# Kernel tuning notes

Hardware: AMD Instinct MI355X
Metric: run time of the kernel (lower is better)

The kernel has to match this reference:

```python
"""One inference step of a Hymba-style hybrid decoder layer stack (DEPTH layers) serving two request groups
with the same weights.

Every layer: x += W_out( concat[ HGRN2 head group , differential-attention head group ] ) with both groups
reading ONE combined input projection of RMSNorm(x); then x += SwiGLU(RMSNorm(x)); final RMSNorm.

Inputs:
  x_prompt   (BATCH, SEQ, D_MODEL)          new sequences, positions 0..SEQ-1
  x_sample   (DEC_BATCH, DEC_SEQ, D_MODEL)  new tokens at positions PAST_LEN..PAST_LEN+DEC_SEQ-1
  cache_k    (DEPTH, N_PHYS, PAGE_SIZE, A_HEADS, 2, A_DK)  paged differential-attention keys (two maps)
  cache_v    (DEPTH, N_PHYS, PAGE_SIZE, A_HEADS, A_DV)     paged values
  state_hgrn (DEPTH, DEC_BATCH, R_HEADS, R_DK, R_DV)       HGRN2 recurrent matrix state
  page_table (DEC_BATCH, N_PAGES) int32, N_PAGES = PAST_LEN // PAGE_SIZE
  weights (see setup_inputs)
Output tuple:
  (y_prompt  (BATCH, SEQ, D_MODEL),
   y_sample  (DEC_BATCH, DEC_SEQ, D_MODEL),
   k_prompt  (DEPTH, BATCH, SEQ, A_HEADS, 2, A_DK),
   v_prompt  (DEPTH, BATCH, SEQ, A_HEADS, A_DV),
   s_prompt  (DEPTH, BATCH, R_HEADS, R_DK, R_DV),
   k_sample  (DEPTH, DEC_BATCH, DEC_SEQ, A_HEADS, 2, A_DK),
   v_sample  (DEPTH, DEC_BATCH, DEC_SEQ, A_HEADS, A_DV),
   s_sample  (DEPTH, DEC_BATCH, R_HEADS, R_DK, R_DV))
"""
import math
import jax, jax.numpy as jnp
from jax import lax
import numpy as np

D_MODEL = 1024
BATCH = 2
SEQ = 8192
DEPTH = 1
DEC_BATCH = 128
DEC_SEQ = 1
PAST_LEN = 2048
PAGE_SIZE = 128

MIX_WIDTH = D_MODEL
R_WIDTH = MIX_WIDTH // 2
A_WIDTH = MIX_WIDTH - R_WIDTH
R_EXPAND = 128
R_HEADS = R_WIDTH // R_EXPAND
R_DK = R_EXPAND
R_DV = R_WIDTH // R_HEADS
A_HEADS = 4
A_DV = A_WIDTH // A_HEADS
A_DK = A_DV // 2
D_FF = -(-8 * D_MODEL // (3 * 256)) * 256
CHUNK = 64
Q_BLOCK = 128
EPS = 1e-6
PROJ_SIZES = (R_HEADS * R_DK, R_HEADS * R_DK, R_WIDTH, R_WIDTH,
              2 * A_HEADS * A_DK, 2 * A_HEADS * A_DK, A_WIDTH)
D_IN = sum(PROJ_SIZES)


def rmsnorm(x, g):
    xf = x.astype(jnp.float32)
    y = xf * lax.rsqrt(jnp.mean(xf * xf, axis=-1, keepdims=True) + EPS)
    return (y * g.astype(jnp.float32)).astype(x.dtype)


def project(h, w_in_l, lb_l):
    """Combined input projection; columns partitioned among all head groups."""
    B, T, _ = h.shape
    p = jnp.einsum('btd,de->bte', h, w_in_l)
    offs = np.cumsum(PROJ_SIZES)[:-1].tolist()
    rq, rf, ri, rg, aq, ak, av = jnp.split(p, offs, axis=-1)
    f = lb_l + (1.0 - lb_l) * jax.nn.sigmoid(rf.astype(jnp.float32))
    logf = jnp.log(f).reshape(B, T, R_HEADS, R_DK)
    rk = (1.0 - f).reshape(B, T, R_HEADS, R_DK)
    rq = jax.nn.silu(rq.astype(jnp.float32)).reshape(B, T, R_HEADS, R_DK)
    rv = ri.astype(jnp.float32).reshape(B, T, R_HEADS, R_DV)
    aq = aq.reshape(B, T, A_HEADS, 2, A_DK)
    ak = ak.reshape(B, T, A_HEADS, 2, A_DK)
    av = av.reshape(B, T, A_HEADS, A_DV)
    return rq, rk, rv, logf, rg, aq, ak, av


def hgrn_chunked(q, k, v, logf, s0):
    """Chunkwise exact form of S_t = diag(f_t) S_{t-1} + k_t v_t^T, o_t = S_t^T q_t.
    q,k,logf: (B,T,H,DK) f32; v: (B,T,H,DV); s0: (B,H,DK,DV)."""
    B, T, H, DK = q.shape
    DV = v.shape[-1]
    n = T // CHUNK

    def to_chunks(a):
        return a.reshape(B, n, CHUNK, H, a.shape[-1]).transpose(1, 0, 3, 2, 4)

    causal = jnp.tril(jnp.ones((CHUNK, CHUNK), dtype=bool))[:, :, None]

    def step(S, blk):
        qb, kb, vb, gb = blk
        b = jnp.cumsum(gb, axis=2)
        o_inter = jnp.einsum('bhtk,bhkv->bhtv', qb * jnp.exp(b), S)
        rel = b[:, :, :, None, :] - b[:, :, None, :, :]
        decay = jnp.exp(jnp.where(causal, rel, -jnp.inf))
        A = jnp.einsum('bhtk,bhsk,bhtsk->bhts', qb, kb, decay)
        o = o_inter + jnp.einsum('bhts,bhsv->bhtv', A, vb)
        b_last = b[:, :, -1:, :]
        S_new = jnp.exp(b_last[:, :, 0, :])[..., None] * S + jnp.einsum(
            'bhsk,bhsv->bhkv', kb * jnp.exp(b_last - b), vb)
        return S_new, o

    S_fin, o = lax.scan(step, s0, (to_chunks(q), to_chunks(k), to_chunks(v), to_chunks(logf)))
    o = o.transpose(1, 0, 3, 2, 4).reshape(B, T, H, DV)
    return o, S_fin


def hgrn_recurrent(q, k, v, logf, s0):
    """Per-token form of the same recurrence, continuing from carried state s0."""
    def step(S, xs):
        qt, kt, vt, gt = xs
        S = jnp.exp(gt)[..., None] * S + kt[..., None] * vt[..., None, :]
        return S, jnp.einsum('bhk,bhkv->bhv', qt, S)

    S_fin, o = lax.scan(step, s0, (q.swapaxes(0, 1), k.swapaxes(0, 1),
                                   v.swapaxes(0, 1), logf.swapaxes(0, 1)))
    return o.swapaxes(0, 1), S_fin


def diff_attend(q, k, v, q_pos, lam, lam_init, subln_l):
    """Differential attention (NoPE). q (B,Q,H,2,DK), k (B,K,H,2,DK), v (B,K,H,DV); key j at position j."""
    s = jnp.einsum('bqhmd,bkhmd->bhmqk', q.astype(jnp.float32), k.astype(jnp.float32)) * (A_DK ** -0.5)
    mask = jnp.arange(k.shape[1])[None, :] <= q_pos[:, None]
    p = jax.nn.softmax(jnp.where(mask, s, -jnp.inf), axis=-1)
    attn = p[:, :, 0] - lam * p[:, :, 1]
    o = jnp.einsum('bhqk,bkhv->bqhv', attn, v.astype(jnp.float32))
    return rmsnorm(o, subln_l) * (1.0 - lam_init)


def diff_prompt(aq, ak, av, lam, lam_init, subln_l):
    B, T = aq.shape[:2]
    nb = T // Q_BLOCK
    qb = aq.reshape(B, nb, Q_BLOCK, A_HEADS, 2, A_DK).transpose(1, 0, 2, 3, 4, 5)
    pos = jnp.arange(T).reshape(nb, Q_BLOCK)
    o = lax.map(lambda a: diff_attend(a[0], ak, av, a[1], lam, lam_init, subln_l), (qb, pos))
    return o.transpose(1, 0, 2, 3, 4).reshape(B, T, A_HEADS, A_DV)


def diff_sample(aq, ak, av, cache_k_l, cache_v_l, page_table, lam, lam_init, subln_l):
    DB, T = aq.shape[:2]
    past = page_table.shape[1] * PAGE_SIZE
    k_past = cache_k_l[page_table].reshape(DB, past, A_HEADS, 2, A_DK)
    v_past = cache_v_l[page_table].reshape(DB, past, A_HEADS, A_DV)
    k = jnp.concatenate([k_past.astype(ak.dtype), ak], axis=1)
    v = jnp.concatenate([v_past.astype(av.dtype), av], axis=1)
    q_pos = past + jnp.arange(T)
    return diff_attend(aq, k, v, q_pos, lam, lam_init, subln_l)


def merge(o_r, g, o_a, r_gnorm_l, w_out_l, dtype):
    B, T = o_r.shape[:2]
    o_r = rmsnorm(o_r, r_gnorm_l) * jax.nn.silu(g.astype(jnp.float32)).reshape(B, T, R_HEADS, R_DV)
    o = jnp.concatenate([o_r.reshape(B, T, R_WIDTH), o_a.reshape(B, T, A_WIDTH)], axis=-1).astype(dtype)
    return jnp.einsum('bte,ed->btd', o, w_out_l)


def swiglu(h, wg, wu, wd):
    return jnp.einsum('btf,fd->btd', jax.nn.silu(jnp.einsum('btd,df->btf', h, wg)) * jnp.einsum('btd,df->btf', h, wu), wd)


def setup_inputs(seed: int = 0) -> dict:
    key = jax.random.key(seed)
    ks = jax.random.split(key, 24)
    n_pages = PAST_LEN // PAGE_SIZE
    n_phys = (DEC_BATCH * n_pages * 5) // 4
    f32 = jnp.float32
    nrm = lambda k, shape, s: jax.random.normal(k, shape, f32) * s
    x_prompt = nrm(ks[0], (BATCH, SEQ, D_MODEL), 1.0)
    x_sample = nrm(ks[1], (DEC_BATCH, DEC_SEQ, D_MODEL), 1.0)
    cache_k = nrm(ks[2], (DEPTH, n_phys, PAGE_SIZE, A_HEADS, 2, A_DK), 1.0)
    cache_v = nrm(ks[3], (DEPTH, n_phys, PAGE_SIZE, A_HEADS, A_DV), 1.0)
    state_hgrn = nrm(ks[4], (DEPTH, DEC_BATCH, R_HEADS, R_DK, R_DV), 0.5)
    page_table = jax.random.permutation(ks[5], n_phys)[:DEC_BATCH * n_pages].reshape(DEC_BATCH, n_pages).astype(jnp.int32)
    return {
        "x_prompt": x_prompt,
        "x_sample": x_sample,
        "cache_k": cache_k,
        "cache_v": cache_v,
        "state_hgrn": state_hgrn,
        "page_table": page_table,
        "w_in": nrm(ks[6], (DEPTH, D_MODEL, D_IN), D_MODEL ** -0.5),
        "w_out": nrm(ks[7], (DEPTH, MIX_WIDTH, D_MODEL), MIX_WIDTH ** -0.5),
        "lb_param": nrm(ks[8], (DEPTH + 1, R_HEADS * R_DK), 0.1),
        "r_gnorm": 1.0 + nrm(ks[9], (DEPTH, R_DV), 0.02),
        "lam_q1": nrm(ks[10], (DEPTH, A_DK), 0.1),
        "lam_k1": nrm(ks[11], (DEPTH, A_DK), 0.1),
        "lam_q2": nrm(ks[12], (DEPTH, A_DK), 0.1),
        "lam_k2": nrm(ks[13], (DEPTH, A_DK), 0.1),
        "a_subln": 1.0 + nrm(ks[14], (DEPTH, A_DV), 0.02),
        "norm_mix": 1.0 + nrm(ks[15], (DEPTH, D_MODEL), 0.02),
        "norm_ffn": 1.0 + nrm(ks[16], (DEPTH, D_MODEL), 0.02),
        "w_gate": nrm(ks[17], (DEPTH, D_MODEL, D_FF), D_MODEL ** -0.5),
        "w_up": nrm(ks[18], (DEPTH, D_MODEL, D_FF), D_MODEL ** -0.5),
        "w_down": nrm(ks[19], (DEPTH, D_FF, D_MODEL), D_FF ** -0.5),
        "norm_final": 1.0 + nrm(ks[20], (D_MODEL,), 0.02),
    }


def reference(x_prompt, x_sample, cache_k, cache_v, state_hgrn, page_table, w_in, w_out, lb_param,
              r_gnorm, lam_q1, lam_k1, lam_q2, lam_k2, a_subln, norm_mix, norm_ffn, w_gate, w_up,
              w_down, norm_final):
    hp, hs = x_prompt, x_sample
    B = x_prompt.shape[0]
    lb_all = jnp.cumsum(jax.nn.softmax(lb_param.astype(jnp.float32), axis=0), axis=0)
    kp, vp, sp, kss, vss, sss = [], [], [], [], [], []
    for l in range(DEPTH):
        lam_init = 0.8 - 0.6 * math.exp(-0.3 * l)
        lam = (jnp.exp(jnp.sum(lam_q1[l].astype(jnp.float32) * lam_k1[l].astype(jnp.float32)))
               - jnp.exp(jnp.sum(lam_q2[l].astype(jnp.float32) * lam_k2[l].astype(jnp.float32))) + lam_init)
        rq, rk, rv, logf, rg, aq, ak, av = project(rmsnorm(hp, norm_mix[l]), w_in[l], lb_all[l])
        s0 = jnp.zeros((B, R_HEADS, R_DK, R_DV), jnp.float32)
        o_r, s_new = hgrn_chunked(rq, rk, rv, logf, s0)
        o_a = diff_prompt(aq, ak, av, lam, lam_init, a_subln[l])
        hp = hp + merge(o_r, rg, o_a, r_gnorm[l], w_out[l], hp.dtype)
        hp = hp + swiglu(rmsnorm(hp, norm_ffn[l]), w_gate[l], w_up[l], w_down[l])
        kp.append(ak); vp.append(av); sp.append(s_new)
        rq, rk, rv, logf, rg, aq, ak, av = project(rmsnorm(hs, norm_mix[l]), w_in[l], lb_all[l])
        o_r, s_new = hgrn_recurrent(rq, rk, rv, logf, state_hgrn[l].astype(jnp.float32))
        o_a = diff_sample(aq, ak, av, cache_k[l], cache_v[l], page_table, lam, lam_init, a_subln[l])
        hs = hs + merge(o_r, rg, o_a, r_gnorm[l], w_out[l], hs.dtype)
        hs = hs + swiglu(rmsnorm(hs, norm_ffn[l]), w_gate[l], w_up[l], w_down[l])
        kss.append(ak); vss.append(av); sss.append(s_new)
    y_prompt = rmsnorm(hp, norm_final)
    y_sample = rmsnorm(hs, norm_final)
    k_prompt = jnp.stack(kp)
    v_prompt = jnp.stack(vp)
    s_prompt = jnp.stack(sp)
    k_sample = jnp.stack(kss)
    v_sample = jnp.stack(vss)
    s_sample = jnp.stack(sss)
    return (y_prompt, y_sample, k_prompt, v_prompt, s_prompt, k_sample, v_sample, s_sample)
```

## Files before the change

kernel.hip:

```cpp
#include <hip/hip_runtime.h>
#include <hip/hip_bf16.h>
#include <cstdio>
#include <cstdint>

constexpr int DM = 1024, NBATCH = 2, SEQ = 8192, MP = NBATCH * SEQ, MS = 128, MT = MP + MS;
constexpr int DIN = 3584, DFF = 2816, NGU = 2 * DFF;
constexpr int NPAGES = 16, PAGE = 128;
constexpr int CH = 64, NCH = SEQ / CH, NHU = NBATCH * 4 * NCH;
constexpr float EPS = 1e-6f;
constexpr float LOG2E = 1.4426950408889634f, LN2 = 0.6931471805599453f;
constexpr float LAM_INIT = 0.2f;

#define GAS __attribute__((address_space(1)))
#define LAS __attribute__((address_space(3)))
typedef unsigned short bf16;
typedef unsigned v4u __attribute__((ext_vector_type(4)));
typedef unsigned v2u __attribute__((ext_vector_type(2)));
typedef float f32x4 __attribute__((ext_vector_type(4)));
typedef float f32x16 __attribute__((ext_vector_type(16)));
typedef short bf16x8 __attribute__((ext_vector_type(8)));
typedef GAS unsigned gu32;
#define RLX_AGENT __ATOMIC_RELAXED, __HIP_MEMORY_SCOPE_AGENT
#define LDS_WAIT() asm volatile("s_waitcnt lgkmcnt(0)" ::: "memory")
#define VM_WAIT() asm volatile("s_waitcnt vmcnt(0)" ::: "memory")
// ... 565 lines not shown

template <int MODE>
__device__ __forceinline__ void p0_transpose_item(const float* W, int K, int N, bf16* WT, const float* kscale, float* scr, int item, int lane) {
    const int nblk = N / 32, kb = item / nblk, nb = item % nblk, k0 = 64 * kb, n0 = 32 * nb;
#pragma unroll 8
    for (int i = 0; i < 32; ++i) { const int kk = 2 * i + (lane >> 5); float w = W[(size_t)(k0 + kk) * N + n0 + (lane & 31)]; if (kscale) w *= kscale[k0 + kk]; scr[kk * 33 + (lane & 31)] = w; }
    LDS_WAIT(); asm volatile("" ::: "memory");
    const int c = lane & 7;
#pragma unroll
    for (int j = 0; j < 4; ++j) { const int n = (lane >> 3) + 8 * j; const float* s = scr + (8 * c) * 33 + n;
        v4u o; o.x = pk2(s[0 * 33], s[1 * 33]); o.y = pk2(s[2 * 33], s[3 * 33]); o.z = pk2(s[4 * 33], s[5 * 33]); o.w = pk2(s[6 * 33], s[7 * 33]);
        const int gn = n0 + n; const int drow = MODE == 0 ? gn : ((gn >> 2) * 8 + (gn & 3) + (MODE == 2 ? 4 : 0));
        *(v4u*)(WT + (size_t)drow * K + k0 + 8 * c) = o; }
    LDS_WAIT(); asm volatile("" ::: "memory");
}
__device__ __forceinline__ void rms_row_to_bf16(const float* xrow, const float* gain, bf16* orow, int lane) {
    const f32x4* xr = (const f32x4*)xrow + lane; const f32x4* gr = (const f32x4*)gain + lane;
    f32x4 v[4]; float s = 0.f;
#pragma unroll
    for (int j = 0; j < 4; ++j) { v[j] = xr[64 * j]; s += (v[j].x * v[j].x + v[j].y * v[j].y) + (v[j].z * v[j].z + v[j].w * v[j].w); }
    const float rstd = __builtin_amdgcn_rsqf(wave_sum(s) * (1.f / DM) + EPS);
    unsigned long long* o8 = (unsigned long long*)orow + lane;
#pragma unroll
    for (int j = 0; j < 4; ++j) { const f32x4 g = gr[64 * j]; o8[64 * j] = (unsigned long long)pk2(v[j].x * rstd * g.x, v[j].y * rstd * g.y) | ((unsigned long long)pk2(v[j].z * rstd * g.z, v[j].w * rstd * g.w) << 32); }
}
__device__ __forceinline__ void rms_row_inplace(float* xrow, const float* gain, int lane) {
    f32x4* xr = (f32x4*)xrow + lane; const f32x4* gr = (const f32x4*)gain + lane;
    f32x4 v[4]; float s = 0.f;
#pragma unroll
    for (int j = 0; j < 4; ++j) { v[j] = xr[64 * j]; s += (v[j].x * v[j].x + v[j].y * v[j].y) + (v[j].z * v[j].z + v[j].w * v[j].w); }
    const float rstd = __builtin_amdgcn_rsqf(wave_sum(s) * (1.f / DM) + EPS);
#pragma unroll
    for (int j = 0; j < 4; ++j) { const f32x4 g = gr[64 * j]; xr[64 * j] = v[j] * rstd * g; }
}

template <int KDIM>
__device__ __forceinline__ f32x4 mini_tile(const bf16* A, const bf16* Brow, int wave, int lane) {
    const bf16* ap = A + (size_t)(16 * wave + (lane & 15)) * KDIM + 8 * (lane >> 4);
    const bf16* bp = Brow + 8 * (lane >> 4);
    f32x4 acc = {0.f, 0.f, 0.f, 0.f};
#pragma unroll 8
    for (int k0 = 0; k0 < KDIM; k0 += 32) {
        const bf16x8 a = *(const bf16x8*)(ap + k0), b = *(const bf16x8*)(bp + k0);
        acc = __builtin_amdgcn_mfma_f32_16x16x32_bf16(a, b, acc, 0, 0, 0);
    }
    return acc;
}

namespace hg {
constexpr int QT_OFF = 0, KT_OFF = 64 * 272, KTT_OFF = KT_OFF + 64 * 272, VT_OFF = KTT_OFF + 128 * 144, AM_OFF = VT_OFF + 128 * 144, SEG_OFF = AM_OFF + 64 * 144, SCL_OFF = SEG_OFF + 2048;
__device__ __forceinline__ void h1_unit(unsigned char* lds, int u, const bf16* QS, const float* G, const bf16* VR, bf16* QBg, float* KVT, float* DEC, float* OI, int tid, int wave, int lane) {
    const int bh = u >> 7, c = u & 127, b = bh >> 2, h = bh & 3, row0 = b * SEQ + c * CH, colb = h * 128;
    const int col = tid & 127, seg = tid >> 7;
    unsigned char* QT = lds + QT_OFF; unsigned char* KT = lds + KT_OFF; unsigned char* KTT = lds + KTT_OFF; unsigned char* VT = lds + VT_OFF; unsigned char* AM = lds + AM_OFF;
    float* SEG = (float*)(lds + SEG_OFF); float* SCL = (float*)(lds + SCL_OFF);
    float cs[16]; unsigned short qs[16], vv[16];
    { const size_t base = (size_t)(row0 + seg * 16) * 512 + colb + col;
#pragma unroll
      for (int j = 0; j < 16; ++j) { cs[j] = G[base + (size_t)j * 512]; qs[j] = QS[base + (size_t)j * 512]; vv[j] = VR[base + (size_t)j * 512]; } }
    float gk[16];
#pragma unroll
    for (int j = 0; j < 16; ++j) gk[j] = 1.0f - fexp(cs[j]);
#pragma unroll
    for (int j = 1; j < 16; ++j) cs[j] += cs[j - 1];
    SEG[seg * 128 + col] = cs[15];
    __syncthreads();
    const float t0 = SEG[col], t1 = SEG[128 + col], t2 = SEG[256 + col], t3 = SEG[384 + col];
    const float pre = (seg > 0 ? t0 : 0.f) + (seg > 1 ? t1 : 0.f) + (seg > 2 ? t2 : 0.f);
    const float bref = t0 + t1, blast = (t0 + t1) + (t2 + t3);
    if (seg == 0) { DEC[(size_t)u * 128 + col] = fexp(blast); SCL[col] = fexp(blast - bref); }
    unsigned ktp[8], vtp[8];
#pragma unroll
    for (int j = 0; j < 16; j += 2) {
        float kt2[2];
#pragma unroll
        for (int e = 0; e < 2; ++e) { const int jj = j + e; const float bb = cs[jj] + pre, qv = bf2f(qs[jj]);
            const float qt = qv * fexp(bb - bref), kt = gk[jj] * fexp(bref - bb), qb = qv * fexp(bb);
            const int row = seg * 16 + jj;
            *(unsigned short*)(QT + row * 272 + col * 2) = (unsigned short)f2bf(qt);
            *(unsigned short*)(KT + row * 272 + col * 2) = (unsigned short)f2bf(kt);
            QBg[(size_t)(row0 + row) * 512 + colb + col] = (unsigned short)f2bf(qb);
            kt2[e] = kt; }
        ktp[j >> 1] = pk2(kt2[0], kt2[1]); vtp[j >> 1] = (unsigned)vv[j] | ((unsigned)vv[j + 1] << 16);
    }
    *(v4u*)(KTT + col * 144 + seg * 32) = (v4u){ktp[0], ktp[1], ktp[2], ktp[3]}; *(v4u*)(KTT + col * 144 + seg * 32 + 16) = (v4u){ktp[4], ktp[5], ktp[6], ktp[7]};
    *(v4u*)(VT + col * 144 + seg * 32) = (v4u){vtp[0], vtp[1], vtp[2], vtp[3]}; *(v4u*)(VT + col * 144 + seg * 32 + 16) = (v4u){vtp[4], vtp[5], vtp[6], vtp[7]};
    __syncthreads();
    const int r = lane & 31, hh = lane >> 5;
#pragma unroll
    for (int tt = 0; tt < 2; ++tt) { const int vi = wave >> 1, ki = (wave & 1) * 2 + tt;
        const f32x16 acc = mm32(VT + vi * 32 * 144, 144, KTT + ki * 32 * 144, 144, 4, r, hh);
        const int k = ki * 32 + r; const float sc = SCL[k];
#pragma unroll
        for (int i = 0; i < 16; ++i) { const int v = vi * 32 + crow32(i, hh); KVT[((size_t)u * 128 + v) * 128 + k] = acc[i] * sc; } }
    if (wave < 4) { const int ti = wave >> 1, si = wave & 1;
        const f32x16 acc = mm32(QT + ti * 32 * 272, 272, KT + si * 32 * 272, 272, 8, r, hh);
        const int s = si * 32 + r;
#pragma unroll
        for (int i = 0; i < 16; ++i) { const int t = ti * 32 + crow32(i, hh); *(unsigned short*)(AM + t * 144 + s * 2) = (unsigned short)f2bf(s <= t ? acc[i] : 0.f); } }
    __syncthreads();
    { const int ti = wave >> 2, vi = wave & 3;
        const f32x16 acc = mm32(AM + ti * 32 * 144, 144, VT + vi * 32 * 144, 144, 4, r, hh);
        const int v = vi * 32 + r;
#pragma unroll
        for (int i = 0; i < 16; ++i) { const int t = ti * 32 + crow32(i, hh); OI[(size_t)(row0 + t) * 512 + colb + v] = acc[i]; } }
    __syncthreads();
}
__device__ __forceinline__ void h2_scan(int idx, const float* KVT, const float* DEC, bf16* ST, float* sout) {
    const int bh = idx >> 14, vk = idx & 16383, k = idx & 127, v = (idx >> 7) & 127;
    const float* kv = KVT + (size_t)bh * 128 * 16384 + vk; const float* dc = DEC + (size_t)bh * 128 * 128 + k; bf16* st = ST + (size_t)bh * 128 * 16384 + vk;
    float s = 0.f;
    for (int c0 = 0; c0 < NCH; c0 += 8) {
        float a[8], d[8];
#pragma unroll
        for (int j = 0; j < 8; ++j) { a[j] = kv[(size_t)(c0 + j) * 16384]; d[j] = dc[(c0 + j) * 128]; }
#pragma unroll
        for (int j = 0; j < 8; ++j) { st[(size_t)(c0 + j) * 16384] = (unsigned short)f2bf(s); s = d[j] * s + a[j]; }
    }
    sout[((size_t)bh * 128 + k) * 128 + v] = s;
}
constexpr int QBL_OFF = 0, STL_OFF = 64 * 272, RS_OFF = STL_OFF + 128 * 272;
__device__ __forceinline__ void h3_unit(unsigned char* lds, int u, const bf16* QBg, const bf16* ST, const float* OI, const bf16* GS, const float* rgn, bf16* MRG, int tid, int wave, int lane) {
    const int bh = u >> 7, c = u & 127, b = bh >> 2, h = bh & 3, row0 = b * SEQ + c * CH, colb = h * 128;
    unsigned char* QBL = lds + QBL_OFF; unsigned char* STL = lds + STL_OFF; float* RS = (float*)(lds + RS_OFF);
#pragma unroll
    for (int i = 0; i < 2; ++i) { const int q = tid + 512 * i, row = q >> 4, c16 = q & 15;
        *(v4u*)(QBL + row * 272 + c16 * 16) = *(const v4u*)(QBg + (size_t)(row0 + row) * 512 + colb + c16 * 8); }
#pragma unroll
    for (int i = 0; i < 4; ++i) { const int q = tid + 512 * i, v = q >> 4, c16 = q & 15;
        *(v4u*)(STL + v * 272 + c16 * 16) = *(const v4u*)(ST + ((size_t)u * 128 + v) * 128 + c16 * 8); }
    __syncthreads();
    const int r = lane & 31, hh = lane >> 5, ti = wave >> 2, vi = wave & 3, v = vi * 32 + r;
    const f32x16 acc = mm32(QBL + ti * 32 * 272, 272, STL + vi * 32 * 272, 272, 8, r, hh);
    float o[16];
#pragma unroll
    for (int i = 0; i < 16; ++i) { const int t = ti * 32 + crow32(i, hh); o[i] = acc[i] + OI[(size_t)(row0 + t) * 512 + colb + v];
        float ss = o[i] * o[i];
#pragma unroll
        for (int ofs = 1; ofs < 32; ofs <<= 1) ss += __shfl_xor(ss, ofs);
        if (r == 0) RS[t * 4 + vi] = ss; }
    __syncthreads();
    const float gn = rgn[v];
#pragma unroll
    for (int i = 0; i < 16; ++i) { const int t = ti * 32 + crow32(i, hh);
        const f32x4 p = *(const f32x4*)(RS + t * 4); const float rstd = __builtin_amdgcn_rsqf(((p[0] + p[1]) + (p[2] + p[3])) * (1.0f / 128.0f) + EPS);
        const float gs = bf2f(GS[(size_t)(row0 + t) * 512 + colb + v]);
        MRG[(size_t)(row0 + t) * 1024 + colb + v] = (unsigned short)f2bf(o[i] * rstd * gn * gs); }
    __syncthreads();
}
}

namespace dec {
constexpr int WML_OFF = 0, WO_OFF = 1024, LDS_BYTES = WO_OFF + 8 * 2 * 512 * 4;
__device__ __forceinline__ void partial_unit(unsigned char* lds, int unit, const float* cache_k, const float* cache_v, const int* ptab, const float* PSs, float* PARTML, float* PARTO, int tid, int wave, int lane) {
    const int i = unit >> 4, page = ptab[unit];
    const float* Kp = cache_k + (size_t)page * 65536 + (size_t)(wave * 16) * 512 + 8 * lane;
    const float* Vp = cache_v + (size_t)page * 65536 + (size_t)(wave * 16) * 512 + 8 * lane;
    float* WML = (float*)(lds + WML_OFF); float* WO = (float*)(lds + WO_OFF);
    float q[8];
    { const f32x4 q0 = *(const f32x4*)(PSs + (size_t)i * DIN + 2048 + 8 * lane), q1 = *(const f32x4*)(PSs + (size_t)i * DIN + 2048 + 8 * lane + 4);
#pragma unroll
      for (int e = 0; e < 4; ++e) { q[e] = q0[e] * (0.125f * LOG2E); q[4 + e] = q1[e] * (0.125f * LOG2E); } }
    float s[16];
#define NTL(p) __builtin_nontemporal_load((const f32x4*)(p))
    f32x4 ka[8], kb[8], kc[8], kd[8];
#pragma unroll
    for (int kk = 0; kk < 8; ++kk) { ka[kk] = NTL(Kp + (size_t)kk * 512); kb[kk] = NTL(Kp + (size_t)kk * 512 + 4); }
#pragma unroll
    for (int kk = 0; kk < 8; ++kk) { kc[kk] = NTL(Kp + (size_t)(8 + kk) * 512); kd[kk] = NTL(Kp + (size_t)(8 + kk) * 512 + 4); }
#pragma unroll
    for (int kk = 0; kk < 8; ++kk) {
        float d = (ka[kk][0] * q[0] + ka[kk][1] * q[1]) + (ka[kk][2] * q[2] + ka[kk][3] * q[3]) + (kb[kk][0] * q[4] + kb[kk][1] * q[5]) + (kb[kk][2] * q[6] + kb[kk][3] * q[7]);
        d += __shfl_xor(d, 1); d += __shfl_xor(d, 2); d += __shfl_xor(d, 4);
        s[kk] = d; }
#pragma unroll
    for (int kk = 0; kk < 8; ++kk) { ka[kk] = NTL(Vp + (size_t)kk * 512); kb[kk] = NTL(Vp + (size_t)kk * 512 + 4); }
#pragma unroll
    for (int kk = 0; kk < 8; ++kk) {
        float d = (kc[kk][0] * q[0] + kc[kk][1] * q[1]) + (kc[kk][2] * q[2] + kc[kk][3] * q[3]) + (kd[kk][0] * q[4] + kd[kk][1] * q[5]) + (kd[kk][2] * q[6] + kd[kk][3] * q[7]);
        d += __shfl_xor(d, 1); d += __shfl_xor(d, 2); d += __shfl_xor(d, 4);
        s[8 + kk] = d; }
#pragma unroll
    for (int kk = 0; kk < 8; ++kk) { kc[kk] = NTL(Vp + (size_t)(8 + kk) * 512); kd[kk] = NTL(Vp + (size_t)(8 + kk) * 512 + 4); }
    float mw = s[0];
#pragma unroll
    for (int k = 1; k < 16; ++k) mw = fmaxf(mw, s[k]);
    float lw = 0.f;
#pragma unroll
    for (int k = 0; k < 16; ++k) { s[k] = __builtin_amdgcn_exp2f(s[k] - mw); lw += s[k]; }
    float o0[8], o1[8];
#pragma unroll
    for (int e = 0; e < 8; ++e) { o0[e] = 0.f; o1[e] = 0.f; }
    const int src0 = lane & 48, src1 = (lane & 48) + 8;
#pragma unroll
    for (int kk = 0; kk < 8; ++kk) { const float p0 = __shfl(s[kk], src0), p1 = __shfl(s[kk], src1);
#pragma unroll
        for (int e = 0; e < 4; ++e) { o0[e] += p0 * ka[kk][e]; o0[4 + e] += p0 * kb[kk][e]; o1[e] += p1 * ka[kk][e]; o1[4 + e] += p1 * kb[kk][e]; } }
#pragma unroll
    for (int kk = 0; kk < 8; ++kk) { const float p0 = __shfl(s[8 + kk], src0), p1 = __shfl(s[8 + kk], src1);
#pragma unroll
        for (int e = 0; e < 4; ++e) { o0[e] += p0 * kc[kk][e]; o0[4 + e] += p0 * kd[kk][e]; o1[e] += p1 * kc[kk][e]; o1[4 + e] += p1 * kd[kk][e]; } }
#undef NTL
    if ((lane & 7) == 0) { WML[(wave * 8 + (lane >> 3)) * 2] = mw; WML[(wave * 8 + (lane >> 3)) * 2 + 1] = lw; }
    { float* w0 = WO + (wave * 2 + 0) * 512 + 8 * lane; float* w1 = WO + (wave * 2 + 1) * 512 + 8 * lane;
      *(f32x4*)w0 = (f32x4){o0[0], o0[1], o0[2], o0[3]}; *(f32x4*)(w0 + 4) = (f32x4){o0[4], o0[5], o0[6], o0[7]};
      *(f32x4*)w1 = (f32x4){o1[0], o1[1], o1[2], o1[3]}; *(f32x4*)(w1 + 4) = (f32x4){o1[4], o1[5], o1[6], o1[7]}; }
    __syncthreads();
    { const int h = tid >> 7;
#pragma unroll
      for (int m = 0; m < 2; ++m) { const int hm = 2 * h + m; float M = WML[hm * 2];
#pragma unroll
          for (int w = 1; w < 8; ++w) M = fmaxf(M, WML[(w * 8 + hm) * 2]);
          float L = 0.f, O = 0.f;
#pragma unroll
          for (int w = 0; w < 8; ++w) { const float f = __builtin_amdgcn_exp2f(WML[(w * 8 + hm) * 2] - M); L += f * WML[(w * 8 + hm) * 2 + 1]; O += f * WO[(w * 2 + m) * 512 + tid]; }
          PARTO[((size_t)unit * 2 + m) * 512 + tid] = O;
          if ((tid & 127) == 0) { PARTML[((size_t)unit * 8 + hm) * 2] = M; PARTML[((size_t)unit * 8 + hm) * 2 + 1] = L; } } }
    __syncthreads();
}
__device__ __forceinline__ void combine_item(unsigned char* lds, int i, const float* PSs, const float* PARTML, const float* PARTO, const float* subln, float lam, bf16* MRGs, int tid, int wave, int lane) {
    float* CW = (float*)lds;
    float* SSQ = (float*)(lds + 1024);
    { const int hm = wave;
      const float qv = PSs[(size_t)i * DIN + 2048 + hm * 64 + lane] * (0.125f * LOG2E), kn = PSs[(size_t)i * DIN + 2560 + hm * 64 + lane];
      const float sn = wave_sum(qv * kn);
      float Mj = -1e30f, Lj = 0.f;
      if (lane < 16) { Mj = PARTML[(((size_t)i * 16 + lane) * 8 + hm) * 2]; Lj = PARTML[(((size_t)i * 16 + lane) * 8 + hm) * 2 + 1]; }
      const float M = fmaxf(wave_max(Mj), sn);
      const float wj = (lane < 16) ? __builtin_amdgcn_exp2f(Mj - M) : 0.f, wn = __builtin_amdgcn_exp2f(sn - M);
      const float Lt = wave_sum(wj * Lj) + wn, inv = 1.0f / Lt;
      if (lane < 16) CW[hm * 17 + lane] = wj * inv;
      if (lane == 16) CW[hm * 17 + 16] = wn * inv; }
    __syncthreads();
    const int h = tid >> 7;
    float om[2];
#pragma unroll
    for (int m = 0; m < 2; ++m) { const int hm = 2 * h + m; float a = CW[hm * 17 + 16] * PSs[(size_t)i * DIN + 3072 + tid];
#pragma unroll
        for (int j = 0; j < 16; ++j) a += CW[hm * 17 + j] * PARTO[(((size_t)i * 16 + j) * 2 + m) * 512 + tid];
        om[m] = a; }
    const float a = om[0] - lam * om[1];
    const float ssw = wave_sum(a * a);
    if (lane == 0) SSQ[wave] = ssw;
    __syncthreads();
    const float ss = SSQ[2 * h] + SSQ[2 * h + 1];
    const float rstd = __builtin_amdgcn_rsqf(ss * (1.0f / 128.0f) + EPS);
    MRGs[(size_t)i * 1024 + 512 + tid] = (unsigned short)f2bf(a * rstd * subln[tid & 127] * (1.0f - LAM_INIT));
    __syncthreads();
}
__device__ __forceinline__ void recurrent_unit(unsigned char* lds, int unit, const float* PSs, const float* state, const float* lbp, const float* rgn, float* sout, bf16* MRGs, int tid, int wave, int lane) {
    const int i = unit >> 2, h = unit & 3;
    float* RO = (float*)lds;
    float* SSQ = (float*)(lds + 8192);
    const int v4 = (tid & 31) * 4, ks = tid >> 5;
    const float* ps = PSs + (size_t)i * DIN;
    const f32x4 vv = *(const f32x4*)(ps + 1024 + h * 128 + v4);
    const float* sp = state + ((size_t)unit * 128) * 128 + v4; float* so = sout + ((size_t)unit * 128) * 128 + v4;
    f32x4 po = {0.f, 0.f, 0.f, 0.f};
    f32x4 sold[8];
#pragma unroll
    for (int jj = 0; jj < 8; ++jj) sold[jj] = *(const f32x4*)(sp + (size_t)(ks + 16 * jj) * 128);
#pragma unroll
    for (int jj = 0; jj < 8; ++jj) { const int k = ks + 16 * jj, kc = h * 128 + k;
        const float lb = sigm(lbp[kc] - lbp[512 + kc]); const float f = lb + (1.0f - lb) * sigm(ps[512 + kc]); const float kk = 1.0f - f, qk = siluf(ps[kc]);
        const f32x4 sn = sold[jj] * f + vv * kk; *(f32x4*)(so + (size_t)k * 128) = sn; po += sn * qk; }
    *(f32x4*)(RO + ks * 128 + v4) = po;
    __syncthreads();
    float o = 0.f;
    if (tid < 128) {
#pragma unroll
        for (int j = 0; j < 16; ++j) o += RO[j * 128 + tid];
        const float ssw = wave_sum(o * o); if (lane == 0) SSQ[wave] = ssw; }
    __syncthreads();
    if (tid < 128) { const float rstd = __builtin_amdgcn_rsqf((SSQ[0] + SSQ[1]) * (1.0f / 128.0f) + EPS);
        MRGs[(size_t)i * 1024 + h * 128 + tid] = (unsigned short)f2bf(o * rstd * rgn[tid] * siluf(ps[1536 + h * 128 + tid])); }
    __syncthreads();
}
}
#ifndef MK_N_LAUNCHES
#define MK_N_LAUNCHES 1
#endif
constexpr int N_PHASES = 9;
constexpr int N_LAUNCHES = MK_N_LAUNCHES;
static_assert(N_LAUNCHES == 1 || N_LAUNCHES == N_PHASES, "MK_N_LAUNCHES is 1 or 9");
constexpr size_t MiB = 1u << 20;
constexpr size_t WS_CTL = 0, CTL_ZERO_BYTES = 1 * MiB;
constexpr size_t WS_WIN = 2 * MiB;
constexpr size_t WS_WOUT = 10 * MiB;
constexpr size_t WS_WGU = 12 * MiB;
constexpr size_t WS_WD = 24 * MiB;
constexpr size_t WS_PSS = 30 * MiB;
constexpr size_t WS_PS1 = 32 * MiB;
constexpr size_t WS_PS1S = 33 * MiB;
constexpr size_t WS_DEC = 34 * MiB;
constexpr size_t WS_PML = 35 * MiB;
constexpr size_t WS_PO = 36 * MiB;
constexpr size_t WS_XN = 48 * MiB;
constexpr size_t WS_QS = 96 * MiB, WS_VR = 112 * MiB, WS_GS = 128 * MiB, WS_QA = 144 * MiB, WS_KA = 160 * MiB, WS_VA = 176 * MiB;
constexpr size_t WS_G = 192 * MiB;
constexpr size_t WS_QB = 224 * MiB;
constexpr size_t WS_OI = 240 * MiB;
constexpr size_t WS_KVT = 272 * MiB;
constexpr size_t WS_ST = 336 * MiB;
constexpr size_t WS_MRG = 368 * MiB;
constexpr size_t WS_X1 = 416 * MiB;
constexpr size_t WS_XB = 496 * MiB;
constexpr size_t WS_H = 544 * MiB;
constexpr size_t WS_END = 640 * MiB;
constexpr int CW_TMO = 0, CW_BAR = 4096;
constexpr size_t O_Y = 0, O_YS = (size_t)MP * DM, O_KP = O_YS + (size_t)MS * DM, O_VP = O_KP + (size_t)MP * 512, O_SP = O_VP + (size_t)MP * 512,
                 O_KS = O_SP + 8 * 16384, O_VS = O_KS + (size_t)MS * 512, O_SS = O_VS + (size_t)MS * 512, O_END = O_SS + (size_t)MS * 4 * 16384;
constexpr int RING_OFF = 0, RING_BYTES = 143360;
constexpr int LDSCTL_OFF = RING_BYTES, MISC_OFF = LDSCTL_OFF + 320;
constexpr int LDS_BYTES = 147456;
static_assert(att::LDS_BYTES <= RING_BYTES && MISC_OFF + 128 <= LDS_BYTES, "LDS map");

struct Args { const float* in[21]; const int* ptab; float* out; unsigned char* ws; int ph_lo, ph_hi; };

__global__ void __launch_bounds__(NWAVES * 64, 2) mk_fwd(Args args) {
    extern __shared__ __attribute__((aligned(16))) unsigned char lds[];
    const int tid = threadIdx.x, lane = tid & 63, wave = __builtin_amdgcn_readfirstlane(tid >> 6);
    const int G = gridDim.x, bx = blockIdx.x;
    volatile LAS unsigned* MISC = (volatile LAS unsigned*)((LAS unsigned char*)lds + MISC_OFF);
    unsigned char* ws = args.ws;
    gu32* ctl = (gu32*)(ws + WS_CTL);
    for (int u = tid; u < (LDS_BYTES - LDSCTL_OFF) / 4; u += NWAVES * 64) ((LAS unsigned*)((LAS unsigned char*)lds + LDSCTL_OFF))[u] = 0u;
    __syncthreads();
    XcdBarrier bar; bar.bar = (unsigned*)(ctl + CW_BAR); bar.x = 0; bar.st = nullptr;
    if (N_LAUNCHES == 1) bar = xcd_barrier_post((unsigned*)(ctl + CW_BAR), MISC + 8);
#ifndef BAR_REPS
#define BAR_REPS 1
#endif
#define GRID_BAR() do { if (N_LAUNCHES == 1) { for (int br_ = 0; br_ < BAR_REPS; ++br_) xcd_barrier(bar); } } while (0)
    const int lo = args.ph_lo, hi = args.ph_hi;
#ifndef PHASE_MASK
#define PHASE_MASK 0x1ff
#endif
#define IN(k) (((PHASE_MASK >> (k)) & 1) && lo <= (k) && (k) < hi)
#define BOTH(k) (IN(k) && IN((k) + 1))
#ifndef DBL_MASK
#define DBL_MASK 0
#endif
#define NREP(k) (((DBL_MASK >> (k)) & 1) ? 2 : 1)
    const float* x_p = args.in[0]; const float* x_s = args.in[1]; const float* cache_k = args.in[2]; const float* cache_v = args.in[3]; const float* state = args.in[4];
    const float* w_in = args.in[6]; const float* w_out = args.in[7]; const float* lbp = args.in[8]; const float* rgn = args.in[9];
    const float* lq1 = args.in[10]; const float* lk1 = args.in[11]; const float* lq2 = args.in[12]; const float* lk2 = args.in[13]; const float* subln = args.in[14];
    const float* n_mix = args.in[15]; const float* n_ffn = args.in[16]; const float* w_gate = args.in[17]; const float* w_up = args.in[18]; const float* w_down = args.in[19]; const float* n_fin = args.in[20];
    const int* ptab = args.ptab; float* out = args.out;
    bf16* Win_t = (bf16*)(ws + WS_WIN); bf16* Wout_t = (bf16*)(ws + WS_WOUT); bf16* Wgu_t = (bf16*)(ws + WS_WGU); bf16* Wd_t = (bf16*)(ws + WS_WD);
    float* PSs = (float*)(ws + WS_PSS); float* PS1 = (float*)(ws + WS_PS1); float* PS1s = (float*)(ws + WS_PS1S); float* DEC = (float*)(ws + WS_DEC);
    float* PML = (float*)(ws + WS_PML); float* PO = (float*)(ws + WS_PO);
    bf16* XN = (bf16*)(ws + WS_XN); bf16* QS = (bf16*)(ws + WS_QS); bf16* VR = (bf16*)(ws + WS_VR); bf16* GS = (bf16*)(ws + WS_GS);
    bf16* QA = (bf16*)(ws + WS_QA); bf16* KA = (bf16*)(ws + WS_KA); bf16* VA = (bf16*)(ws + WS_VA); float* Gl = (float*)(ws + WS_G);
    bf16* QBg = (bf16*)(ws + WS_QB); float* OI = (float*)(ws + WS_OI); float* KVT = (float*)(ws + WS_KVT); bf16* ST = (bf16*)(ws + WS_ST);
    bf16* MRG = (bf16*)(ws + WS_MRG); float* X1 = (float*)(ws + WS_X1); bf16* XB = (bf16*)(ws + WS_XB); bf16* Hb = (bf16*)(ws + WS_H);

    if (IN(0)) { _Pragma("unroll") for (int rep = 0; rep < NREP(0); ++rep) {
        float* scr = (float*)(lds + RING_OFF + wave * 16384);
        const int gw = bx * NWAVES + wave, NGW = G * NWAVES;
        constexpr int I_IN = (DM / 64) * (DIN / 32), I_OUT = (DM / 64) * (DM / 32), I_G = (DM / 64) * (DFF / 32), I_D = (DFF / 64) * (DM / 32);
        constexpr int NITEMS = I_IN + I_OUT + 2 * I_G + I_D;
        for (int it = gw; it < NITEMS; it += NGW) {
            int r = it;
            if (r < I_IN) { p0_transpose_item<0>(w_in, DM, DIN, Win_t, nullptr, scr, r, lane); continue; } r -= I_IN;
            if (r < I_OUT) { p0_transpose_item<0>(w_out, DM, DM, Wout_t, nullptr, scr, r, lane); continue; } r -= I_OUT;
            if (r < I_G) { p0_transpose_item<1>(w_gate, DM, DFF, Wgu_t, n_ffn, scr, r, lane); continue; } r -= I_G;
            if (r < I_G) { p0_transpose_item<2>(w_up, DM, DFF, Wgu_t, n_ffn, scr, r, lane); continue; } r -= I_G;
            p0_transpose_item<0>(w_down, DFF, DM, Wd_t, nullptr, scr, r, lane);
        }
        for (int m = gw; m < MT; m += NGW) rms_row_to_bf16(m < MP ? x_p + (size_t)m * DM : x_s + (size_t)(m - MP) * DM, n_mix, XN + (size_t)m * DM, lane);
        __syncthreads(); }
        if (BOTH(0)) GRID_BAR();
    }
    if (IN(1)) { _Pragma("unroll") for (int rep = 0; rep < NREP(1); ++rep) {
        { pg8::Gemm g{XN, Win_t, MP, DIN, DM}; pg8::StaticOrder S; S.init(MP, DIN, G, bx);
          pg8::EpiInProj E{QS, VR, GS, QA, KA, VA, Gl, out + O_KP, out + O_VP, lbp};
          pg8::gemm_phase<pg8::EpiInProj, pg8::StaticOrder, true, true>((LAS unsigned char*)lds + RING_OFF, g, S, E); }
        if (bx >= G / 2) {
            for (int t = bx - G / 2; t < DIN / 16; t += G / 2) { const int n0 = t * 16;
                const f32x4 acc = mini_tile<DM>(XN + (size_t)MP * DM, Win_t + (size_t)(n0 + (lane & 15)) * DM, wave, lane);
                const int c = lane & 15, q = lane >> 4;
#pragma unroll
                for (int i = 0; i < 4; ++i) { const int row = 16 * wave + 4 * q + i; const float v = acc[i];
                    PSs[(size_t)row * DIN + n0 + c] = v;
                    if (n0 >= 2560 && n0 < 3072) out[O_KS + (size_t)row * 512 + (n0 - 2560) + c] = v;
                    if (n0 >= 3072) out[O_VS + (size_t)row * 512 + (n0 - 3072) + c] = v; } }
        } }
        if (BOTH(1)) GRID_BAR();
    }
    if (IN(2)) {
        for (int rep = 0; rep < NREP(9); ++rep) for (int u = bx; u < NHU; u += G) hg::h1_unit(lds + RING_OFF, u, QS, Gl, VR, QBg, KVT, DEC, OI, tid, wave, lane);
        __syncthreads();
        { att::Consts C; const float s1 = wave_sum(lq1[lane] * lk1[lane]), s2 = wave_sum(lq2[lane] * lk2[lane]);
          C.lam = __builtin_bit_cast(float, __builtin_amdgcn_readfirstlane(__builtin_bit_cast(int, fexp(s1) - fexp(s2) + LAM_INIT))); C.oscale = 1.0f - LAM_INIT; C.subln = subln;
          if ((bx & 7) < 4) { for (int rep = 0; rep < NREP(11); ++rep) for (int u = bx; u < MS * NPAGES; u += G) dec::partial_unit(lds + RING_OFF, u, cache_k, cache_v, ptab, PSs, PML, PO, tid, wave, lane); }
          att::attn_phase((char*)lds + RING_OFF, QA, KA, VA, MRG, C, G, bx);
          __syncthreads();
          if ((bx & 7) >= 4) { for (int rep = 0; rep < NREP(11); ++rep) for (int u = bx; u < MS * NPAGES; u += G) dec::partial_unit(lds + RING_OFF, u, cache_k, cache_v, ptab, PSs, PML, PO, tid, wave, lane); } }
        if (BOTH(2)) GRID_BAR();
    }
    if (IN(3)) { _Pragma("unroll") for (int rep = 0; rep < NREP(3); ++rep) {
        for (int idx = bx * 512 + tid; idx < 8 * 16384; idx += G * 512) hg::h2_scan(idx, KVT, DEC, ST, out + O_SP);
        { const float s1 = wave_sum(lq1[lane] * lk1[lane]), s2 = wave_sum(lq2[lane] * lk2[lane]); const float lam = fexp(s1) - fexp(s2) + LAM_INIT;
          for (int i = bx; i < MS; i += G) dec::combine_item(lds + RING_OFF, i, PSs, PML, PO, subln, lam, MRG + (size_t)MP * DM, tid, wave, lane); }
        for (int u = bx; u < MS * 4; u += G) dec::recurrent_unit(lds + RING_OFF, u, PSs, state, lbp, rgn, out + O_SS, MRG + (size_t)MP * DM, tid, wave, lane); }
        if (BOTH(3)) GRID_BAR();
    }
    if (IN(4)) {
        for (int rep = 0; rep < NREP(4); ++rep) for (int u = bx; u < NHU; u += G) hg::h3_unit(lds + RING_OFF, u, QBg, ST, OI, GS, rgn, MRG, tid, wave, lane);
        if (BOTH(4)) GRID_BAR();
    }
    if (IN(5)) { _Pragma("unroll") for (int rep = 0; rep < NREP(5); ++rep) {
        { pg8::Gemm g{MRG, Wout_t, MP, DM, DM}; pg8::StaticOrder S; S.init(MP, DM, G, bx);
          pg8::EpiWout E{x_p, X1, XB, PS1};
          pg8::gemm_phase<pg8::EpiWout, pg8::StaticOrder, true, true>((LAS unsigned char*)lds + RING_OFF, g, S, E); }
        for (int t = bx; t < DM / 16; t += G) { const int n0 = t * 16;
            const f32x4 acc = mini_tile<DM>(MRG + (size_t)MP * DM, Wout_t + (size_t)(n0 + (lane & 15)) * DM, wave, lane);
            const int c = lane & 15, q = lane >> 4;
#pragma unroll
            for (int i = 0; i < 4; ++i) { const int row = 16 * wave + 4 * q + i; const float v = x_s[(size_t)row * DM + n0 + c] + acc[i];
                X1[(size_t)(MP + row) * DM + n0 + c] = v; XB[(size_t)(MP + row) * DM + n0 + c] = (unsigned short)f2bf(v);
                float ss = v * v; ss += __shfl_xor(ss, 1); ss += __shfl_xor(ss, 2); ss += __shfl_xor(ss, 4); ss += __shfl_xor(ss, 8);
                if (c == 0) PS1s[row * 64 + t] = ss; } } }
        if (BOTH(5)) GRID_BAR();
    }
    if (IN(6)) { _Pragma("unroll") for (int rep = 0; rep < NREP(6); ++rep) {
        { pg8::Gemm g{XB, Wgu_t, MP, NGU, DM}; pg8::StaticOrder S; S.init(MP, NGU, G, bx);
          pg8::EpiGateUp E{PS1, Hb};
          pg8::gemm_phase<pg8::EpiGateUp, pg8::StaticOrder, true, true>((LAS unsigned char*)lds + RING_OFF, g, S, E); }
        if (bx >= G / 2) {
            float* RSTD = (float*)(lds + RING_OFF);
            if (tid < MS) { float s = 0.f;
#pragma unroll
                for (int j = 0; j < 16; ++j) { const f32x4 p = *(const f32x4*)(PS1s + tid * 64 + 4 * j); s += (p[0] + p[1]) + (p[2] + p[3]); }
                RSTD[tid] = __builtin_amdgcn_rsqf(s * (1.0f / 1024.0f) + EPS); }
            __syncthreads();
            for (int t = bx - G / 2; t < DFF / 16; t += G / 2) { const int f0 = t * 16, f = f0 + (lane & 15), grow = (f >> 2) * 8 + (f & 3);
                const f32x4 ag = mini_tile<DM>(XB + (size_t)MP * DM, Wgu_t + (size_t)grow * DM, wave, lane);
                const f32x4 au = mini_tile<DM>(XB + (size_t)MP * DM, Wgu_t + (size_t)(grow + 4) * DM, wave, lane);
                const int c = lane & 15, q = lane >> 4;
#pragma unroll
                for (int i = 0; i < 4; ++i) { const int row = 16 * wave + 4 * q + i; const float rs = RSTD[row];
                    Hb[(size_t)(MP + row) * DFF + f0 + c] = (unsigned short)f2bf(siluf(ag[i] * rs) * (au[i] * rs)); } }
            __syncthreads();
        } }
        if (BOTH(6)) GRID_BAR();
    }
    if (IN(7)) { _Pragma("unroll") for (int rep = 0; rep < NREP(7); ++rep) {
        { pg8::Gemm g{Hb, Wd_t, MP, DM, DFF}; pg8::StaticOrder S; S.init(MP, DM, G, bx);
          pg8::EpiDown E{X1, out + O_Y};
          pg8::gemm_phase<pg8::EpiDown, pg8::StaticOrder, true, true>((LAS unsigned char*)lds + RING_OFF, g, S, E); }
        for (int t = bx; t < DM / 16; t += G) { const int n0 = t * 16;
            const f32x4 acc = mini_tile<DFF>(Hb + (size_t)MP * DFF, Wd_t + (size_t)(n0 + (lane & 15)) * DFF, wave, lane);
            const int c = lane & 15, q = lane >> 4;
#pragma unroll
            for (int i = 0; i < 4; ++i) { const int row = 16 * wave + 4 * q + i;
                out[O_YS + (size_t)row * DM + n0 + c] = X1[(size_t)(MP + row) * DM + n0 + c] + acc[i]; } } }
        if (BOTH(7)) GRID_BAR();
    }
    if (IN(8)) {
        const int gw = bx * NWAVES + wave, NGW = G * NWAVES;
        for (int m = gw; m < MT; m += NGW) rms_row_inplace(m < MP ? out + O_Y + (size_t)m * DM : out + O_YS + (size_t)(m - MP) * DM, n_fin, lane);
    }
#undef IN
#undef BOTH
#undef GRID_BAR
}

extern "C" void kernel_launch(void* const* d_in, const int* in_sizes, int n_in, void* d_out, int out_size, void* d_ws, size_t ws_size, hipStream_t stream) {
    static int grid = 0;
    if (grid == 0) {
        if (n_in != 21 || in_sizes[0] != MP * DM || (size_t)out_size != O_END || ws_size < WS_END) {
            fprintf(stderr, "kernel_launch: unexpected shapes (n_in %d, in0 %d, out %d, ws %zu); nothing launched\n", n_in, n_in > 0 ? in_sizes[0] : -1, out_size, ws_size); grid = -1; return; }
        int dev = 0, cus = 0, per_cu = 0;
        if (hipGetDevice(&dev) != hipSuccess || hipDeviceGetAttribute(&cus, hipDeviceAttributeMultiprocessorCount, dev) != hipSuccess) { grid = -1; return; }
        if (hipFuncSetAttribute((const void*)mk_fwd, hipFuncAttributeMaxDynamicSharedMemorySize, LDS_BYTES) != hipSuccess) { fprintf(stderr, "kernel_launch: hipFuncSetAttribute failed\n"); grid = -1; return; }
        if (hipOccupancyMaxActiveBlocksPerMultiprocessor(&per_cu, (const void*)mk_fwd, NWAVES * 64, LDS_BYTES) != hipSuccess || per_cu < 1)
            fprintf(stderr, "kernel_launch: note: occupancy query reports %d workgroups per CU\n", per_cu);
        (void)hipGetLastError();
        grid = cus;
        if (grid > 256) grid = 256;
        grid &= ~7;
    }
    if (grid <= 0) return;
    (void)hipMemsetAsync((char*)d_ws + WS_CTL, 0, CTL_ZERO_BYTES, stream);
    Args a{};
    for (int i = 0; i < 21; ++i) a.in[i] = (const float*)d_in[i];
    a.ptab = (const int*)d_in[5]; a.out = (float*)d_out; a.ws = (unsigned char*)d_ws;
    if (N_LAUNCHES == 1) { a.ph_lo = 0; a.ph_hi = N_PHASES; hipLaunchKernelGGL(mk_fwd, dim3(grid), dim3(NWAVES * 64), LDS_BYTES, stream, a); }
    else for (int p = 0; p < N_PHASES; ++p) { a.ph_lo = p; a.ph_hi = p + 1; hipLaunchKernelGGL(mk_fwd, dim3(grid), dim3(NWAVES * 64), LDS_BYTES, stream, a); }
    const hipError_t le = hipPeekAtLastError();
    if (le != hipSuccess) fprintf(stderr, "kernel_launch: launch failed: %s\n", hipGetErrorName(le));
}
```

Measured before the change: 1.295 ms.

## Process each decode page per wave with online softmax instead of per block

Decode paged-attention partials now give each wave a whole page (128 keys) and run a streaming online softmax over groups of four keys, with double-buffered K/V register loads. This removes the LDS cross-wave merge and its two block barriers, along with the barrier between the prompt-attention phase and the second half of the decode work. Score reductions use DPP lane moves instead of shuffles, and nontemporal loads are now off by default. In exchange each wave does sequential work over 32 groups, so there are fewer parallel units per page and latency per unit is longer.

```diff
diff --git a/kernel.hip b/kernel.hip
--- a/kernel.hip
+++ b/kernel.hip
@@ -741,71 +741,59 @@
 
 namespace dec {
 constexpr int WML_OFF = 0, WO_OFF = 1024, LDS_BYTES = WO_OFF + 8 * 2 * 512 * 4;
-__device__ __forceinline__ void partial_unit(unsigned char* lds, int unit, const float* cache_k, const float* cache_v, const int* ptab, const float* PSs, float* PARTML, float* PARTO, int tid, int wave, int lane) {
+#ifndef DEC_NT
+#define DEC_NT 0
+#endif
+__device__ __forceinline__ void partial_wave(int unit, const float* cache_k, const float* cache_v, const int* ptab, const float* PSs, float* PARTML, float* PARTO, int lane) {
     const int i = unit >> 4, page = ptab[unit];
-    const float* Kp = cache_k + (size_t)page * 65536 + (size_t)(wave * 16) * 512 + 8 * lane;
-    const float* Vp = cache_v + (size_t)page * 65536 + (size_t)(wave * 16) * 512 + 8 * lane;
-    float* WML = (float*)(lds + WML_OFF); float* WO = (float*)(lds + WO_OFF);
+    const float* Kp = cache_k + (size_t)page * 65536 + 8 * lane;
+    const float* Vp = cache_v + (size_t)page * 65536 + 8 * lane;
     float q[8];
     { const f32x4 q0 = *(const f32x4*)(PSs + (size_t)i * DIN + 2048 + 8 * lane), q1 = *(const f32x4*)(PSs + (size_t)i * DIN + 2048 + 8 * lane + 4);
 #pragma unroll
       for (int e = 0; e < 4; ++e) { q[e] = q0[e] * (0.125f * LOG2E); q[4 + e] = q1[e] * (0.125f * LOG2E); } }
-    float s[16];
+#if DEC_NT
 #define NTL(p) __builtin_nontemporal_load((const f32x4*)(p))
-    f32x4 ka[8], kb[8], kc[8], kd[8];
-#pragma unroll
-    for (int kk = 0; kk < 8; ++kk) { ka[kk] = NTL(Kp + (size_t)kk * 512); kb[kk] = NTL(Kp + (size_t)kk * 512 + 4); }
-#pragma unroll
-    for (int kk = 0; kk < 8; ++kk) { kc[kk] = NTL(Kp + (size_t)(8 + kk) * 512); kd[kk] = NTL(Kp + (size_t)(8 + kk) * 512 + 4); }
-#pragma unroll
-    for (int kk = 0; kk < 8; ++kk) {
-        float d = (ka[kk][0] * q[0] + ka[kk][1] * q[1]) + (ka[kk][2] * q[2] + ka[kk][3] * q[3]) + (kb[kk][0] * q[4] + kb[kk][1] * q[5]) + (kb[kk][2] * q[6] + kb[kk][3] * q[7]);
-        d += __shfl_xor(d, 1); d += __shfl_xor(d, 2); d += __shfl_xor(d, 4);
-        s[kk] = d; }
-#pragma unroll
-    for (int kk = 0; kk < 8; ++kk) { ka[kk] = NTL(Vp + (size_t)kk * 512); kb[kk] = NTL(Vp + (size_t)kk * 512 + 4); }
-#pragma unroll
-    for (int kk = 0; kk < 8; ++kk) {
-        float d = (kc[kk][0] * q[0] + kc[kk][1] * q[1]) + (kc[kk][2] * q[2] + kc[kk][3] * q[3]) + (kd[kk][0] * q[4] + kd[kk][1] * q[5]) + (kd[kk][2] * q[6] + kd[kk][3] * q[7]);
-        d += __shfl_xor(d, 1); d += __shfl_xor(d, 2); d += __shfl_xor(d, 4);
-        s[8 + kk] = d; }
-#pragma unroll
-    for (int kk = 0; kk < 8; ++kk) { kc[kk] = NTL(Vp + (size_t)(8 + kk) * 512); kd[kk] = NTL(Vp + (size_t)(8 + kk) * 512 + 4); }
-    float mw = s[0];
-#pragma unroll
-    for (int k = 1; k < 16; ++k) mw = fmaxf(mw, s[k]);
-    float lw = 0.f;
-#pragma unroll
-    for (int k = 0; k < 16; ++k) { s[k] = __builtin_amdgcn_exp2f(s[k] - mw); lw += s[k]; }
-    float o0[8], o1[8];
+#else
+#define NTL(p) (*(const f32x4*)(p))
+#endif
+#define DPPF(x, ctrl) __builtin_bit_cast(float, __builtin_amdgcn_update_dpp(0, __builtin_bit_cast(int, (x)), (ctrl), 0xf, 0xf, true))
+    const bool hi8 = (lane & 8) != 0;
+    float m0 = -1e30f, m1 = -1e30f, l0 = 0.f, l1 = 0.f, o0[8], o1[8];
 #pragma unroll
     for (int e = 0; e < 8; ++e) { o0[e] = 0.f; o1[e] = 0.f; }
-    const int src0 = lane & 48, src1 = (lane & 48) + 8;
-#pragma unroll
-    for (int kk = 0; kk < 8; ++kk) { const float p0 = __shfl(s[kk], src0), p1 = __shfl(s[kk], src1);
-#pragma unroll
-        for (int e = 0; e < 4; ++e) { o0[e] += p0 * ka[kk][e]; o0[4 + e] += p0 * kb[kk][e]; o1[e] += p1 * ka[kk][e]; o1[4 + e] += p1 * kb[kk][e]; } }
-#pragma unroll
-    for (int kk = 0; kk < 8; ++kk) { const float p0 = __shfl(s[8 + kk], src0), p1 = __shfl(s[8 + kk], src1);
-#pragma unroll
-        for (int e = 0; e < 4; ++e) { o0[e] += p0 * kc[kk][e]; o0[4 + e] += p0 * kd[kk][e]; o1[e] += p1 * kc[kk][e]; o1[4 + e] += p1 * kd[kk][e]; } }
+    f32x4 kA[4][2], vA[4][2], kB[4][2], vB[4][2];
+#define LOADG(KX, VX, g) do { _Pragma("unroll") for (int kk = 0; kk < 4; ++kk) { const size_t ro = (size_t)((g) * 4 + kk) * 512; \
+        KX[kk][0] = NTL(Kp + ro); KX[kk][1] = NTL(Kp + ro + 4); VX[kk][0] = NTL(Vp + ro); VX[kk][1] = NTL(Vp + ro + 4); } } while (0)
+#define PROCG(KX, VX) do { float s0[4], s1[4]; \
+        _Pragma("unroll") for (int kk = 0; kk < 4; ++kk) { \
+            float d = (KX[kk][0][0] * q[0] + KX[kk][0][1] * q[1]) + (KX[kk][0][2] * q[2] + KX[kk][0][3] * q[3]) + (KX[kk][1][0] * q[4] + KX[kk][1][1] * q[5]) + (KX[kk][1][2] * q[6] + KX[kk][1][3] * q[7]); \
+            d += DPPF(d, 0xB1); d += DPPF(d, 0x4E); d += DPPF(d, 0x141); const float e_ = DPPF(d, 0x128); s0[kk] = hi8 ? e_ : d; s1[kk] = hi8 ? d : e_; } \
+        const float n0 = fmaxf(fmaxf(fmaxf(s0[0], s0[1]), fmaxf(s0[2], s0[3])), m0), n1 = fmaxf(fmaxf(fmaxf(s1[0], s1[1]), fmaxf(s1[2], s1[3])), m1); \
+        const float a0 = __builtin_amdgcn_exp2f(m0 - n0), a1 = __builtin_amdgcn_exp2f(m1 - n1); m0 = n0; m1 = n1; \
+        float ps0 = 0.f, ps1 = 0.f; \
+        _Pragma("unroll") for (int kk = 0; kk < 4; ++kk) { s0[kk] = __builtin_amdgcn_exp2f(s0[kk] - n0); s1[kk] = __builtin_amdgcn_exp2f(s1[kk] - n1); ps0 += s0[kk]; ps1 += s1[kk]; } \
+        l0 = l0 * a0 + ps0; l1 = l1 * a1 + ps1; \
+        _Pragma("unroll") for (int e = 0; e < 4; ++e) { \
+            o0[e] = o0[e] * a0 + ((s0[0] * VX[0][0][e] + s0[1] * VX[1][0][e]) + (s0[2] * VX[2][0][e] + s0[3] * VX[3][0][e])); \
+            o0[4 + e] = o0[4 + e] * a0 + ((s0[0] * VX[0][1][e] + s0[1] * VX[1][1][e]) + (s0[2] * VX[2][1][e] + s0[3] * VX[3][1][e])); \
+            o1[e] = o1[e] * a1 + ((s1[0] * VX[0][0][e] + s1[1] * VX[1][0][e]) + (s1[2] * VX[2][0][e] + s1[3] * VX[3][0][e])); \
+            o1[4 + e] = o1[4 + e] * a1 + ((s1[0] * VX[0][1][e] + s1[1] * VX[1][1][e]) + (s1[2] * VX[2][1][e] + s1[3] * VX[3][1][e])); } } while (0)
+    LOADG(kA, vA, 0);
+    for (int g = 0; g < 32; g += 2) {
+        LOADG(kB, vB, g + 1);
+        PROCG(kA, vA);
+        if (g + 2 < 32) LOADG(kA, vA, g + 2);
+        PROCG(kB, vB);
+    }
+#undef LOADG
+#undef PROCG
 #undef NTL
-    if ((lane & 7) == 0) { WML[(wave * 8 + (lane >> 3)) * 2] = mw; WML[(wave * 8 + (lane >> 3)) * 2 + 1] = lw; }
-    { float* w0 = WO + (wave * 2 + 0) * 512 + 8 * lane; float* w1 = WO + (wave * 2 + 1) * 512 + 8 * lane;
+#undef DPPF
+    if ((lane & 7) == 0) { const int hm = lane >> 3; PARTML[((size_t)unit * 8 + hm) * 2] = hi8 ? m1 : m0; PARTML[((size_t)unit * 8 + hm) * 2 + 1] = hi8 ? l1 : l0; }
+    { float* w0 = PARTO + ((size_t)unit * 2 + 0) * 512 + 8 * lane; float* w1 = PARTO + ((size_t)unit * 2 + 1) * 512 + 8 * lane;
       *(f32x4*)w0 = (f32x4){o0[0], o0[1], o0[2], o0[3]}; *(f32x4*)(w0 + 4) = (f32x4){o0[4], o0[5], o0[6], o0[7]};
       *(f32x4*)w1 = (f32x4){o1[0], o1[1], o1[2], o1[3]}; *(f32x4*)(w1 + 4) = (f32x4){o1[4], o1[5], o1[6], o1[7]}; }
-    __syncthreads();
-    { const int h = tid >> 7;
-#pragma unroll
-      for (int m = 0; m < 2; ++m) { const int hm = 2 * h + m; float M = WML[hm * 2];
-#pragma unroll
-          for (int w = 1; w < 8; ++w) M = fmaxf(M, WML[(w * 8 + hm) * 2]);
-          float L = 0.f, O = 0.f;
-#pragma unroll
-          for (int w = 0; w < 8; ++w) { const float f = __builtin_amdgcn_exp2f(WML[(w * 8 + hm) * 2] - M); L += f * WML[(w * 8 + hm) * 2 + 1]; O += f * WO[(w * 2 + m) * 512 + tid]; }
-          PARTO[((size_t)unit * 2 + m) * 512 + tid] = O;
-          if ((tid & 127) == 0) { PARTML[((size_t)unit * 8 + hm) * 2] = M; PARTML[((size_t)unit * 8 + hm) * 2 + 1] = L; } } }
-    __syncthreads();
 }
 __device__ __forceinline__ void combine_item(unsigned char* lds, int i, const float* PSs, const float* PARTML, const float* PARTO, const float* subln, float lam, bf16* MRGs, int tid, int wave, int lane) {
     float* CW = (float*)lds;
@@ -982,10 +970,9 @@
         __syncthreads();
         { att::Consts C; const float s1 = wave_sum(lq1[lane] * lk1[lane]), s2 = wave_sum(lq2[lane] * lk2[lane]);
           C.lam = __builtin_bit_cast(float, __builtin_amdgcn_readfirstlane(__builtin_bit_cast(int, fexp(s1) - fexp(s2) + LAM_INIT))); C.oscale = 1.0f - LAM_INIT; C.subln = subln;
-          if ((bx & 7) < 4) { for (int rep = 0; rep < NREP(11); ++rep) for (int u = bx; u < MS * NPAGES; u += G) dec::partial_unit(lds + RING_OFF, u, cache_k, cache_v, ptab, PSs, PML, PO, tid, wave, lane); }
+          if ((bx & 7) < 4) { for (int rep = 0; rep < NREP(11); ++rep) for (int u = bx * NWAVES + wave; u < MS * NPAGES; u += G * NWAVES) dec::partial_wave(u, cache_k, cache_v, ptab, PSs, PML, PO, lane); }
           att::attn_phase((char*)lds + RING_OFF, QA, KA, VA, MRG, C, G, bx);
-          __syncthreads();
-          if ((bx & 7) >= 4) { for (int rep = 0; rep < NREP(11); ++rep) for (int u = bx; u < MS * NPAGES; u += G) dec::partial_unit(lds + RING_OFF, u, cache_k, cache_v, ptab, PSs, PML, PO, tid, wave, lane); } }
+          if ((bx & 7) >= 4) { for (int rep = 0; rep < NREP(11); ++rep) for (int u = bx * NWAVES + wave; u < MS * NPAGES; u += G * NWAVES) dec::partial_wave(u, cache_k, cache_v, ptab, PSs, PML, PO, lane); } }
         if (BOTH(2)) GRID_BAR();
     }
     if (IN(3)) { _Pragma("unroll") for (int rep = 0; rep < NREP(3); ++rep) {
```

New measurement: 1.275 ms. Within noise of the previous version (-1.6%).
